# Optimization experiments

Hardware: AMD Instinct MI355X
Metric: run time of the kernel (lower is better)

Reference implementation:

```python
"""Two-layer hybrid bidirectional encoder trunk (interleaved token mixers).

Layer 0: grouped 2-D Fourier token mixing (FNet style) + linear map, then a
         gated MLP with a centred depthwise conv over positions.
Layer 1: differential attention with bidirectional ALiBi, then the same kind of
         gated conv MLP (own weights).
Every sub-layer: adaLN modulation from the conditioning vector c (shift, scale,
gate) and DeepNorm post-normalisation x <- LN(alpha*x + gate*f(mod(x))).

Inputs:  x (BATCH, SEQ, D_MODEL) float32, c (BATCH, D_MODEL) float32, weights.
Output:  (BATCH, SEQ, D_MODEL)
"""
import math
import jax, jax.numpy as jnp
from jax import lax

D_MODEL = 1024
BATCH = 4
SEQ = 4096
DEPTH = 2

N_MIXERS = 2
FNET_GROUPS = 8
FNET_GROUP_DIM = D_MODEL // FNET_GROUPS
DIFF_HEADS = 8
DK = D_MODEL // (2 * DIFF_HEADS)
DV = 2 * DK
QK_WIDTH = DIFF_HEADS * 2 * DK
V_WIDTH = DIFF_HEADS * DV
Q_BLOCK = 128
ALIBI_MAX_BIAS = 8.0
D_FF = 2816
CONV_WIDTH = 3
LN_EPS = 1e-5
ALPHA = (2.0 * DEPTH) ** 0.25
BETA = (8.0 * DEPTH) ** -0.25


def layer_norm(x, g=None, b=None, eps=LN_EPS):
    xf = x.astype(jnp.float32)
    mu = jnp.mean(xf, axis=-1, keepdims=True)
    xc = xf - mu
    var = jnp.mean(jnp.square(xc), axis=-1, keepdims=True)
    y = xc * lax.rsqrt(var + eps)
    if g is not None:
        y = y * g.astype(jnp.float32) + b.astype(jnp.float32)
    return y.astype(x.dtype)


def modulate(x, shift, scale):
    return layer_norm(x) * (1 + scale[:, None, :]) + shift[:, None, :]


def fourier_mixer(h, w_out):
    B, S, D = h.shape
    hg = h.astype(jnp.float32).reshape(B, S, FNET_GROUPS, FNET_GROUP_DIM)
    f = jnp.fft.fft2(hg, axes=(1, 3), norm="ortho").real
    return f.reshape(B, S, D).astype(h.dtype) @ w_out


def diff_attention(h, w_in, lq1, lk1, lq2, lk2, subln_g, w_out, layer_idx):
    B, S, _ = h.shape
    qkv = h @ w_in
    q = qkv[..., :QK_WIDTH].astype(jnp.float32).reshape(B, S, DIFF_HEADS, 2, DK)
    k = qkv[..., QK_WIDTH:2 * QK_WIDTH].astype(jnp.float32).reshape(B, S, DIFF_HEADS, 2, DK)
    v = qkv[..., 2 * QK_WIDTH:].astype(jnp.float32).reshape(B, S, DIFF_HEADS, DV)

    lam_init = 0.8 - 0.6 * math.exp(-0.3 * layer_idx)
    lam = (jnp.exp(jnp.sum(lq1.astype(jnp.float32) * lk1.astype(jnp.float32)))
           - jnp.exp(jnp.sum(lq2.astype(jnp.float32) * lk2.astype(jnp.float32)))
           + lam_init)
    slopes = jnp.exp2(-ALIBI_MAX_BIAS * jnp.arange(1, DIFF_HEADS + 1, dtype=jnp.float32) / DIFF_HEADS)

    nb = S // Q_BLOCK
    qb = q.reshape(B, nb, Q_BLOCK, DIFF_HEADS, 2, DK).transpose(1, 0, 2, 3, 4, 5) * (DK ** -0.5)
    pos_k = jnp.arange(S, dtype=jnp.float32)

    def one_block(args):
        q_blk, blk = args
        pos_q = (blk * Q_BLOCK + jnp.arange(Q_BLOCK)).astype(jnp.float32)
        dist = jnp.abs(pos_q[:, None] - pos_k[None, :])
        bias = -slopes[:, None, None] * dist
        s = jnp.einsum('bqhcd,bkhcd->bhcqk', q_blk, k) + bias[None, :, None]
        p = jax.nn.softmax(s, axis=-1)
        a = p[:, :, 0] - lam * p[:, :, 1]
        return jnp.einsum('bhqk,bkhd->bqhd', a, v)

    o = lax.map(one_block, (qb, jnp.arange(nb)))
    o = o.transpose(1, 0, 2, 3, 4).reshape(B, S, DIFF_HEADS, DV)
    o = o * lax.rsqrt(jnp.mean(jnp.square(o), axis=-1, keepdims=True) + LN_EPS)
    o = o * subln_g.astype(jnp.float32) * (1.0 - lam_init)
    return o.reshape(B, S, V_WIDTH).astype(h.dtype) @ w_out


def conv_gated_ffn(h, w_up, conv_w, conv_b, w_down):
    u = h @ w_up
    up = jnp.pad(u, ((0, 0), (1, 1), (0, 0)))
    u = up[:, :-2] * conv_w[0] + up[:, 1:-1] * conv_w[1] + up[:, 2:] * conv_w[2] + conv_b
    val, gate = u[..., :D_FF], u[..., D_FF:]
    return (jax.nn.gelu(gate, approximate=False) * val) @ w_down


def setup_inputs(seed: int = 0) -> dict:
    key = jax.random.key(seed)
    keys = iter(jax.random.split(key, 64))

    def nrm(shape, scale):
        return jax.random.normal(next(keys), shape, jnp.float32) * scale

    def gain(n):
        return 1.0 + nrm((n,), 0.02)

    d = {}
    d["x"] = nrm((BATCH, SEQ, D_MODEL), 1.0)
    d["c"] = nrm((BATCH, D_MODEL), 1.0)

    def ada(prefix):
        d[prefix + "ada_w"] = nrm((D_MODEL, 6 * D_MODEL), 0.5 * D_MODEL ** -0.5)
        d[prefix + "ada_b"] = nrm((6 * D_MODEL,), 0.01)

    def ln(name):
        d[name + "_g"] = gain(D_MODEL)
        d[name + "_b"] = nrm((D_MODEL,), 0.01)

    def ffn(prefix):
        d[prefix + "ffn_w_up"] = nrm((D_MODEL, 2 * D_FF), BETA * D_MODEL ** -0.5)
        d[prefix + "ffn_conv_w"] = nrm((CONV_WIDTH, 2 * D_FF), CONV_WIDTH ** -0.5)
        d[prefix + "ffn_conv_b"] = nrm((2 * D_FF,), 0.01)
        d[prefix + "ffn_w_down"] = nrm((D_FF, D_MODEL), BETA * D_FF ** -0.5)

    ada("l0_")
    d["l0_fnet_w_out"] = nrm((D_MODEL, D_MODEL), BETA * D_MODEL ** -0.5)
    ln("l0_ln_mix")
    ffn("l0_")
    ln("l0_ln_ffn")

    ada("l1_")
    w_qk = nrm((D_MODEL, 2 * QK_WIDTH), D_MODEL ** -0.5)
    w_v = nrm((D_MODEL, V_WIDTH), BETA * D_MODEL ** -0.5)
    d["l1_attn_w_in"] = jnp.concatenate([w_qk, w_v], axis=1)
    d["l1_attn_lambda_q1"] = nrm((DK,), 0.1)
    d["l1_attn_lambda_k1"] = nrm((DK,), 0.1)
    d["l1_attn_lambda_q2"] = nrm((DK,), 0.1)
    d["l1_attn_lambda_k2"] = nrm((DK,), 0.1)
    d["l1_attn_subln_g"] = gain(DV)
    d["l1_attn_w_out"] = nrm((V_WIDTH, D_MODEL), BETA * V_WIDTH ** -0.5)
    ln("l1_ln_mix")
    ffn("l1_")
    ln("l1_ln_ffn")
    return d


def reference(x, c,
              l0_ada_w, l0_ada_b, l0_fnet_w_out, l0_ln_mix_g, l0_ln_mix_b,
              l0_ffn_w_up, l0_ffn_conv_w, l0_ffn_conv_b, l0_ffn_w_down, l0_ln_ffn_g, l0_ln_ffn_b,
              l1_ada_w, l1_ada_b, l1_attn_w_in, l1_attn_lambda_q1, l1_attn_lambda_k1,
              l1_attn_lambda_q2, l1_attn_lambda_k2, l1_attn_subln_g, l1_attn_w_out,
              l1_ln_mix_g, l1_ln_mix_b,
              l1_ffn_w_up, l1_ffn_conv_w, l1_ffn_conv_b, l1_ffn_w_down, l1_ln_ffn_g, l1_ln_ffn_b):
    ada_w = (l0_ada_w, l1_ada_w)
    ada_b = (l0_ada_b, l1_ada_b)
    ln_mix = ((l0_ln_mix_g, l0_ln_mix_b), (l1_ln_mix_g, l1_ln_mix_b))
    ln_ffn = ((l0_ln_ffn_g, l0_ln_ffn_b), (l1_ln_ffn_g, l1_ln_ffn_b))
    ffn_p = ((l0_ffn_w_up, l0_ffn_conv_w, l0_ffn_conv_b, l0_ffn_w_down),
             (l1_ffn_w_up, l1_ffn_conv_w, l1_ffn_conv_b, l1_ffn_w_down))
    mixer_a_p = ((l0_fnet_w_out,),)
    mixer_b_p = ((l1_attn_w_in, l1_attn_lambda_q1, l1_attn_lambda_k1, l1_attn_lambda_q2,
                  l1_attn_lambda_k2, l1_attn_subln_g, l1_attn_w_out),)

    c_act = jax.nn.silu(c)
    for i in range(DEPTH):
        mod = c_act @ ada_w[i] + ada_b[i]
        sh1, sc1, g1, sh2, sc2, g2 = jnp.split(mod, 6, axis=-1)

        h = modulate(x, sh1, sc1)
        if i % N_MIXERS == 0:
            y = fourier_mixer(h, *mixer_a_p[i // N_MIXERS])
        else:
            y = diff_attention(h, *mixer_b_p[i // N_MIXERS], layer_idx=i)
        x = layer_norm(ALPHA * x + g1[:, None, :] * y, *ln_mix[i])

        h = modulate(x, sh2, sc2)
        y = conv_gated_ffn(h, *ffn_p[i])
        x = layer_norm(ALPHA * x + g2[:, None, :] * y, *ln_ffn[i])
    return x
```

## Files before the change

### kernel.hip

```cpp
#include <hip/hip_runtime.h>
#include <hip/hip_cooperative_groups.h>
#include <cstdio>
#include <cstdint>
namespace cg = cooperative_groups;

#ifndef MK_ONE_LAUNCH
#define MK_ONE_LAUNCH 1
#endif

#define LAS __attribute__((address_space(3)))
typedef unsigned short bf16_t;
typedef short bf16x8 __attribute__((ext_vector_type(8)));
typedef float f32x4 __attribute__((ext_vector_type(4)));
typedef float f32x2 __attribute__((ext_vector_type(2)));
typedef float f32x16 __attribute__((ext_vector_type(16)));
typedef unsigned u32x4 __attribute__((ext_vector_type(4)));
typedef unsigned u32x2 __attribute__((ext_vector_type(2)));

constexpr int NB = 4, SEQ = 4096, DM = 1024, MTOK = NB * SEQ, DFF = 2816, NUP = 2 * DFF, NH = 8;
constexpr float LN_EPS = 1e-5f;
constexpr float ALPHA = 1.4142135623730951f;
constexpr float LAM_INIT = 0.35550906759096926f;
constexpr float C2 = 0.125f * 1.4426950408889634f;
constexpr float LOG2E = 1.4426950408889634f;

constexpr size_t MiB = 1u << 20;
constexpr size_t WS_MODPART = 0;
constexpr size_t WS_MOD = 2 * MiB;
constexpr size_t WS_SCAL = 2 * MiB + 512 * 1024;
constexpr size_t WS_BAR = 2 * MiB + 768 * 1024;
constexpr size_t WS_STATS = 2 * MiB + 896 * 1024;
constexpr size_t WS_UEDGE = 3 * MiB;
constexpr size_t WS_XT = 9 * MiB;
constexpr size_t WS_H = 73 * MiB;
constexpr size_t WS_CS = 105 * MiB;
constexpr size_t WS_UT = 137 * MiB;
constexpr size_t WS_ACT = 105 * MiB;
constexpr size_t WS_QK = 105 * MiB;
constexpr size_t WS_VT = 169 * MiB;
constexpr size_t WS_WCS = 211 * MiB;
constexpr size_t WS_UP0 = 215 * MiB;
constexpr size_t WS_DN0 = 226 * MiB;
constexpr size_t WS_WIN = WS_DN0 + 5632 * 1024;
constexpr size_t WS_WO = WS_WIN + 6 * MiB;
constexpr size_t WS_UP1 = WS_WO + 2 * MiB;
constexpr size_t WS_DN1 = WS_UP1 + 11 * MiB;
constexpr size_t WS_END = WS_DN1 + 5632 * 1024;
static_assert(WS_END <= 256 * MiB, "workspace map");

constexpr int LDS_BYTES = 147456;
constexpr int XCH_OFF = 131072;

__device__ __forceinline__ unsigned f2bf(float f) { unsigned u = __builtin_bit_cast(unsigned, f); return (u + 0x7fffu + ((u >> 16) & 1u)) >> 16; }
__device__ __forceinline__ unsigned pk2(float lo, float hi) { return f2bf(lo) | (f2bf(hi) << 16); }
__device__ __forceinline__ unsigned cvt_pk_bf16(float lo, float hi) { unsigned r; asm volatile("v_cvt_pk_bf16_f32 %0, %1, %2" : "=v"(r) : "v"(lo), "v"(hi)); return r; }
__device__ __forceinline__ float bf2f(short s) { return __builtin_bit_cast(float, ((unsigned)(unsigned short)s) << 16); }
__device__ __forceinline__ float wave_sum(float v) {
#pragma unroll
    for (int o = 1; o < 64; o <<= 1) v += __shfl_xor(v, o);
    return v;
}
__device__ __forceinline__ float max3f(float a, float b, float c) { float r; asm("v_max3_f32 %0, %1, %2, %3" : "=v"(r) : "v"(a), "v"(b), "v"(c)); return r; }
__device__ __forceinline__ float half_swap_max(float m) { auto rr = __builtin_amdgcn_permlane32_swap(__float_as_uint(m), __float_as_uint(m), false, false); return fmaxf(__uint_as_float(rr[0]), __uint_as_float(rr[1])); }
__device__ __forceinline__ float half_swap_sum(float m) { auto rr = __builtin_amdgcn_permlane32_swap(__float_as_uint(m), __float_as_uint(m), false, false); return __uint_as_float(rr[0]) + __uint_as_float(rr[1]); }

__device__ __forceinline__ f32x2 gelu_pk(f32x2 v) {
    const f32x2 av = __builtin_elementwise_abs(v), d = av * 0.2316418882f + 1.0f;
    f32x2 t; t.x = __builtin_amdgcn_rcpf(d.x); t.y = __builtin_amdgcn_rcpf(d.y);
    f32x2 q = t * 0.5307027145f + (-0.7265760135f); q = q * t + 0.7107068705f; q = q * t + (-0.142248368f); q = q * t + 0.127414796f; q = q * t;
    const f32x2 s = (v * v) * (-0.72134752044f);
    f32x2 e; e.x = __builtin_amdgcn_exp2f(s.x); e.y = __builtin_amdgcn_exp2f(s.y);
    const f32x2 m = v * (q * e), r = v - m;
    f32x2 o; o.x = v.x < 0.f ? m.x : r.x; o.y = v.y < 0.f ? m.y : r.y; return o;
}
__device__ __forceinline__ float gelu1(float x) { f32x2 r = gelu_pk((f32x2){x, x}); return r.x; }

constexpr int BM = 256, BK = 64, HALF = 128, HTB = HALF * BK * 2, NXCD = 8, WGM = 8;
__device__ __forceinline__ int lds_byte(int r, int c) { const int st = (r >> 4) * 2 + (c >> 5), rr = r & 15, cc = c & 31, ob = rr * 64 + cc * 2; return st * 1024 + (ob ^ (((ob >> 9) & 1) << 5)); }
__device__ __forceinline__ void stage_rc(int b, int& R, int& C) { const int st = b / 1024, sb = b % 1024, swz = sb ^ (((sb >> 9) & 1) << 5); R = (st >> 1) * 16 + swz / 64; C = (st & 1) * 32 + (swz % 64) / 2; }
__device__ __forceinline__ int perm32(int rho) { const int n = rho >> 4, i = rho & 15; return 8 * (i >> 2) + 4 * n + (i & 3); }

struct Unit { int pm, pn, am, bn; };
struct Gemm { const bf16_t* A; const bf16_t* Bt; int lda, ldb, K; };

struct Order {
    int nM, nN, nwg, G, c, mode;
    __device__ void init(int nM_, int nN_, int G_, int c_, int mode_) { nM = nM_; nN = nN_; nwg = nM * nN; G = G_; c = c_; mode = mode_; }
    __device__ bool next(int i, Unit& u) const {
        const long L = (long)i * G + c; if (L >= nwg) return false;
        int wgid = (int)L; { const int q = nwg / NXCD, r = nwg % NXCD, xcd = wgid % NXCD, off = wgid / NXCD; wgid = (xcd < r ? xcd * (q + 1) : r * (q + 1) + (xcd - r) * q) + off; }
        const int nig = WGM * nN, gid = wgid / nig, fm = gid * WGM, gsz = (nM - fm) < WGM ? (nM - fm) : WGM;
        u.pm = fm + ((wgid % nig) % gsz); u.pn = (wgid % nig) / gsz;
        if (mode == 1) { u.am = u.pm & 15; u.bn = (u.pm >> 4) * 4 + u.pn; }
        else if (mode == 2) { u.am = 8 + u.pm; u.bn = u.pn; }
        else { u.am = u.pm; u.bn = u.pn; }
        return true;
    }
};
struct OrderU {
    int G, c;
    __device__ bool next(int i, Unit& u) const {
        const long L = (long)i * G + c; if (L >= 256) return false;
        const int l = (int)L, pnq = l & 7, pmq = (l >> 3) & 3, part = (l >> 5) & 1, b = l >> 6;
        u.am = part * 4 + pmq; u.bn = b * 16 + part * 8 + pnq; u.pm = u.am; u.pn = u.bn; return true;
    }
};

struct EpiQK {
    static constexpr bool PERM = true;
    bf16_t* O; unsigned* kmax2;
    __device__ __forceinline__ void operator()(f32x4 (&acc)[2][2][4][2], const Unit& u, int wid, int lane) const {
        const int wr = wid >> 2, wc = wid & 3, fr = lane & 15, fq = lane >> 4;
        if (u.pn >= 4) {
            float mx0 = 0.f, mx1 = 0.f;
#pragma unroll
            for (int ai = 0; ai < 2; ++ai)
#pragma unroll
                for (int m = 0; m < 4; ++m)
#pragma unroll
                    for (int bj = 0; bj < 2; ++bj) { const f32x4 v0 = acc[ai][bj][m][0], v1 = acc[ai][bj][m][1];
                        float q = (v0[0] * v0[0] + v0[1] * v0[1]) + (v0[2] * v0[2] + v0[3] * v0[3]) + (v1[0] * v1[0] + v1[1] * v1[1]) + (v1[2] * v1[2] + v1[3] * v1[3]);
                        q += __shfl_xor(q, 16); q += __shfl_xor(q, 32);
                        if (bj == 0) mx0 = fmaxf(mx0, q); else mx1 = fmaxf(mx1, q); }
#pragma unroll
            for (int o = 1; o < 16; o <<= 1) { mx0 = fmaxf(mx0, __shfl_xor(mx0, o)); mx1 = fmaxf(mx1, __shfl_xor(mx1, o)); }
            if (lane == 0) { const int b = u.pm >> 4, hd = 2 * (u.pn - 4);
                atomicMax(kmax2 + ((b * 8 + hd) * 2 + (wc >> 1)) * 2 + (wc & 1), __float_as_uint(mx0));
                atomicMax(kmax2 + ((b * 8 + hd + 1) * 2 + (wc >> 1)) * 2 + (wc & 1), __float_as_uint(mx1)); }
        }
        const float sc = (u.pn < 4) ? C2 : 1.f;
        const int row0 = u.pm * BM + wr * 64 + fr, col0 = u.pn * BM + wc * 32 + 8 * fq;
#pragma unroll
        for (int ai = 0; ai < 2; ++ai)
#pragma unroll
            for (int m = 0; m < 4; ++m) { bf16_t* rowp = O + (size_t)(row0 + ai * HALF + m * 16) * 2048 + col0;
#pragma unroll
                for (int bj = 0; bj < 2; ++bj) { const f32x4 v0 = acc[ai][bj][m][0] * sc, v1 = acc[ai][bj][m][1] * sc;
                    u32x4 w; w.x = cvt_pk_bf16(v0[0], v0[1]); w.y = cvt_pk_bf16(v0[2], v0[3]); w.z = cvt_pk_bf16(v1[0], v1[1]); w.w = cvt_pk_bf16(v1[2], v1[3]);
                    *(u32x4*)(rowp + bj * HALF) = w; } }
    }
};
struct EpiUt {
    static constexpr bool PERM = true;
    bf16_t* O;
    __device__ __forceinline__ void operator()(f32x4 (&acc)[2][2][4][2], const Unit& u, int wid, int lane) const {
        const int wr = wid >> 2, wc = wid & 3, fr = lane & 15, fq = lane >> 4;
        const int b = u.bn >> 4, kk0 = (u.bn & 15) * 256 + wc * 32 + 8 * fq;
        const int c0 = (u.am & 3) * 256 + wr * 64 + fr;
#pragma unroll
        for (int ai = 0; ai < 2; ++ai)
#pragma unroll
            for (int m = 0; m < 4; ++m) { bf16_t* rowp = O + ((size_t)(b * 1024 + c0 + ai * HALF + m * 16)) * 4096 + kk0;
#pragma unroll
                for (int bj = 0; bj < 2; ++bj) { const f32x4 v0 = acc[ai][bj][m][0], v1 = acc[ai][bj][m][1];
                    u32x4 w; w.x = cvt_pk_bf16(v0[0], v0[1]); w.y = cvt_pk_bf16(v0[2], v0[3]); w.z = cvt_pk_bf16(v1[0], v1[1]); w.w = cvt_pk_bf16(v1[2], v1[3]);
                    if (kk0 + bj * HALF == 2048) {
                        bf16_t* p = rowp + bj * HALF;
                        p[1] = (bf16_t)(w.x >> 16); *(unsigned*)(p + 2) = w.y; *(unsigned*)(p + 4) = w.z; *(unsigned*)(p + 6) = w.w;
                    } else *(u32x4*)(rowp + bj * HALF) = w; } }
    }
};
struct EpiVT {
    static constexpr bool PERM = true;
    bf16_t* O;
    __device__ __forceinline__ void operator()(f32x4 (&acc)[2][2][4][2], const Unit& u, int wid, int lane) const {
        const int wr = wid >> 2, wc = wid & 3, fr = lane & 15, fq = lane >> 4;
        const int b = u.bn >> 4, n0 = (u.bn & 15) * 256 + wc * 32 + 8 * fq;
        const int odd = (n0 >> 3) & 1, base16 = n0 & ~15;
        const int d0 = u.pm * 256 + wr * 64 + fr;
#pragma unroll
        for (int ai = 0; ai < 2; ++ai)
#pragma unroll
            for (int m = 0; m < 4; ++m) { bf16_t* rowp = O + ((size_t)(b * 1024 + d0 + ai * HALF + m * 16)) * 4096 + base16;
#pragma unroll
                for (int bj = 0; bj < 2; ++bj) { const f32x4 v0 = acc[ai][bj][m][0], v1 = acc[ai][bj][m][1];
                    u32x2 w0, w1; w0.x = cvt_pk_bf16(v0[0], v0[1]); w0.y = cvt_pk_bf16(v0[2], v0[3]); w1.x = cvt_pk_bf16(v1[0], v1[1]); w1.y = cvt_pk_bf16(v1[2], v1[3]);
                    *(u32x2*)(rowp + bj * HALF + (odd ? 4 : 0)) = w0; *(u32x2*)(rowp + bj * HALF + (odd ? 12 : 8)) = w1; } }
    }
};
struct EpiResid {
    static constexpr bool PERM = false;
    const float* X; float* T; const float* gate;
    __device__ __forceinline__ void operator()(f32x4 (&acc)[2][2][4][2], const Unit& u, int wid, int lane) const {
        const int wr = wid >> 2, wc = wid & 3, fr = lane & 15, fq = lane >> 4;
        const int b = u.pm >> 4, row0 = u.pm * BM + wr * 64 + fr, col0 = u.pn * BM + wc * 32 + 4 * fq;
#pragma unroll
        for (int bj = 0; bj < 2; ++bj)
#pragma unroll
            for (int n = 0; n < 2; ++n) { const int col = col0 + bj * HALF + n * 16; const f32x4 gv = *(const f32x4*)(gate + b * 6144 + col);
#pragma unroll
                for (int ai = 0; ai < 2; ++ai) {
#pragma unroll
                    for (int m = 0; m < 4; ++m) { const size_t off = (size_t)(row0 + ai * HALF + m * 16) * DM + col;
                        const f32x4 xv = *(const f32x4*)(X + off); *(f32x4*)(T + off) = xv * ALPHA + gv * acc[ai][bj][m][n]; }
                    asm volatile("" ::: "memory"); } }
    }
};
struct EpiResidLN {
    static constexpr bool PERM = false;
    const float* X; float* T; const float* gate; const float* stats; const float* lg; const float* lb;
    __device__ __forceinline__ void operator()(f32x4 (&acc)[2][2][4][2], const Unit& u, int wid, int lane) const {
        const int wr = wid >> 2, wc = wid & 3, fr = lane & 15, fq = lane >> 4;
        const int b = u.pm >> 4, row0 = u.pm * BM + wr * 64 + fr, col0 = u.pn * BM + wc * 32 + 4 * fq;
        f32x2 st[2][4];
#pragma unroll
        for (int ai = 0; ai < 2; ++ai)
#pragma unroll
            for (int m = 0; m < 4; ++m) st[ai][m] = *(const f32x2*)(stats + 2 * (size_t)(row0 + ai * HALF + m * 16));
#pragma unroll
        for (int bj = 0; bj < 2; ++bj)
#pragma unroll
            for (int n = 0; n < 2; ++n) { const int col = col0 + bj * HALF + n * 16; const f32x4 gv = *(const f32x4*)(gate + b * 6144 + col);
                const f32x4 lgv = *(const f32x4*)(lg + col), lbv = *(const f32x4*)(lb + col);
#pragma unroll
                for (int ai = 0; ai < 2; ++ai) {
#pragma unroll
                    for (int m = 0; m < 4; ++m) { const size_t off = (size_t)(row0 + ai * HALF + m * 16) * DM + col;
                        const f32x4 xv = *(const f32x4*)(X + off); const f32x4 x1 = (xv - st[ai][m].x) * st[ai][m].y * lgv + lbv;
                        *(f32x4*)(T + off) = x1 * ALPHA + gv * acc[ai][bj][m][n]; }
                    asm volatile("" ::: "memory"); } }
    }
};
__device__ __forceinline__ float dpp_up(float prev_lane0_src, float cur) {
    return __builtin_bit_cast(float, __builtin_amdgcn_update_dpp(__builtin_bit_cast(int, prev_lane0_src), __builtin_bit_cast(int, cur), 0x111, 0xf, 0xf, false)); }
__device__ __forceinline__ float dpp_dn(float next_lane15_src, float cur) {
    return __builtin_bit_cast(float, __builtin_amdgcn_update_dpp(__builtin_bit_cast(int, next_lane15_src), __builtin_bit_cast(int, cur), 0x101, 0xf, 0xf, false)); }
__device__ __forceinline__ float dpp_ror1(float v) { return __builtin_bit_cast(float, __builtin_amdgcn_update_dpp(0, __builtin_bit_cast(int, v), 0x121, 0xf, 0xf, false)); }
__device__ __forceinline__ float dpp_ror15(float v) { return __builtin_bit_cast(float, __builtin_amdgcn_update_dpp(0, __builtin_bit_cast(int, v), 0x12F, 0xf, 0xf, false)); }

struct EpiFFN {
    static constexpr bool PERM = true;
    bf16_t* act; float* uedge; const float* cw; const float* cb; LAS float* xch;
    __device__ __forceinline__ void operator()(f32x4 (&acc)[2][2][4][2], const Unit& u, int wid, int lane) const {
        const int wr = wid >> 2, wc = wid & 3, fr = lane & 15, fq = lane >> 4;
        LAS f32x4* X = (LAS f32x4*)xch;
#pragma unroll
        for (int ai = 0; ai < 2; ++ai)
#pragma unroll
            for (int bj = 0; bj < 2; ++bj)
#pragma unroll
                for (int n = 0; n < 2; ++n) {
                    if (fr == 0)  X[(((((wid * 2 + ai) * 2 + 0) * 2 + bj) * 2 + n) * 4) + fq] = acc[ai][bj][0][n];
                    if (fr == 15) X[(((((wid * 2 + ai) * 2 + 1) * 2 + bj) * 2 + n) * 4) + fq] = acc[ai][bj][3][n];
                }
        {
            const int colb = u.pn * 256 + wc * 32 + 8 * fq;
            if (wr == 0 && fr < 2) {
#pragma unroll
                for (int bj = 0; bj < 2; ++bj)
#pragma unroll
                    for (int n = 0; n < 2; ++n) *(f32x4*)(uedge + (size_t)(u.pm * 4 + fr) * NUP + colb + bj * HALF + 4 * n) = acc[0][bj][0][n];
            }
            if (wr == 1 && fr >= 14) {
#pragma unroll
                for (int bj = 0; bj < 2; ++bj)
#pragma unroll
                    for (int n = 0; n < 2; ++n) *(f32x4*)(uedge + (size_t)(u.pm * 4 + 2 + (fr - 14)) * NUP + colb + bj * HALF + 4 * n) = acc[1][bj][3][n];
            }
        }
        asm volatile("s_waitcnt lgkmcnt(0)\n\ts_barrier" ::: "memory");
        const int ch0 = u.pn * 128 + wc * 32 + 8 * fq;
#pragma unroll
        for (int n = 0; n < 2; ++n) {
            const int ch = ch0 + 4 * n;
            const f32x4 wv0 = *(const f32x4*)(cw + ch), wv1 = *(const f32x4*)(cw + NUP + ch), wv2 = *(const f32x4*)(cw + 2 * NUP + ch), bv = *(const f32x4*)(cb + ch);
            const f32x4 wg0 = *(const f32x4*)(cw + DFF + ch), wg1 = *(const f32x4*)(cw + NUP + DFF + ch), wg2 = *(const f32x4*)(cw + 2 * NUP + DFF + ch), bg = *(const f32x4*)(cb + DFF + ch);
#pragma unroll
            for (int ai = 0; ai < 2; ++ai) {
                const bool has_prev = !(wr == 0 && ai == 0), has_next = !(wr == 1 && ai == 1);
                const int pw = (wr == 1) ? wid - 4 : wid + 4, pai = (wr == 1) ? ai : 0;
                const int nw = (wr == 0) ? wid + 4 : wid - 4, nai = (wr == 0) ? ai : 1;
                f32x4 pv = (f32x4){0.f, 0.f, 0.f, 0.f}, pg = pv, nv = pv, ng = pv;
                if (has_prev) { pv = X[(((((pw * 2 + pai) * 2 + 1) * 2 + 0) * 2 + n) * 4) + fq]; pg = X[(((((pw * 2 + pai) * 2 + 1) * 2 + 1) * 2 + n) * 4) + fq]; }
                if (has_next) { nv = X[(((((nw * 2 + nai) * 2 + 0) * 2 + 0) * 2 + n) * 4) + fq]; ng = X[(((((nw * 2 + nai) * 2 + 0) * 2 + 1) * 2 + n) * 4) + fq]; }
#pragma unroll
                for (int m = 0; m < 4; ++m) {
                    const f32x4 cv = acc[ai][0][m][n], cg = acc[ai][1][m][n];
                    f32x4 uv, ug, dv, dg;
#pragma unroll
                    for (int e = 0; e < 4; ++e) {
                        const float xv = (m == 0) ? pv[e] : dpp_ror1(pv[e]), xg = (m == 0) ? pg[e] : dpp_ror1(pg[e]);
                        uv[e] = dpp_up(xv, cv[e]); ug[e] = dpp_up(xg, cg[e]);
                        const float yv = (m == 3) ? nv[e] : dpp_ror15(acc[ai][0][m + 1 > 3 ? 3 : m + 1][n][e]), yg = (m == 3) ? ng[e] : dpp_ror15(acc[ai][1][m + 1 > 3 ? 3 : m + 1][n][e]);
                        dv[e] = dpp_dn(yv, cv[e]); dg[e] = dpp_dn(yg, cg[e]);
                    }
                    const f32x4 val = wv0 * uv + wv1 * cv + wv2 * dv + bv;
                    const f32x4 gat = wg0 * ug + wg1 * cg + wg2 * dg + bg;
                    const f32x2 g01 = gelu_pk((f32x2){gat[0], gat[1]}), g23 = gelu_pk((f32x2){gat[2], gat[3]});
                    f32x4 r; r.x = __uint_as_float(cvt_pk_bf16(g01.x * val[0], g01.y * val[1])); r.y = __uint_as_float(cvt_pk_bf16(g23.x * val[2], g23.y * val[3])); r.z = 0.f; r.w = 0.f;
                    acc[ai][0][m][n] = r;
                    pv = cv; pg = cg;
                }
            }
        }
        const int row0 = u.pm * BM + wr * 64 + fr;
#pragma unroll
        for (int ai = 0; ai < 2; ++ai)
#pragma unroll
            for (int m = 0; m < 4; ++m) {
                u32x4 w; w.x = __float_as_uint(acc[ai][0][m][0].x); w.y = __float_as_uint(acc[ai][0][m][0].y); w.z = __float_as_uint(acc[ai][0][m][1].x); w.w = __float_as_uint(acc[ai][0][m][1].y);
                *(u32x4*)(act + (size_t)(row0 + ai * HALF + m * 16) * DFF + ch0) = w;
            }
    }
};

template <class Epi, class Sched>
__device__ __forceinline__ void gemm_phase(LAS unsigned char* lds, const Gemm g, const Sched& S, const Epi& E) {
    const int tid = threadIdx.x, wid = __builtin_amdgcn_readfirstlane(tid >> 6), lane = tid & 63, wr = wid >> 2, wc = wid & 3, fr = lane & 15, fq = lane >> 4;
    const int K = g.K, nt = K / BK;
    unsigned voffA[2], voffB[2];
#pragma unroll
    for (int i = 0; i < 2; ++i) { int R, C; stage_rc(tid * 16 + i * 8192, R, C); const int Rb = Epi::PERM ? ((R & ~31) + perm32(R & 31)) : R;
        voffA[i] = (unsigned)(R * g.lda + C) * 2u; voffB[i] = (unsigned)(Rb * g.ldb + C) * 2u; }
    const size_t kstep = (size_t)(BK * 2);
    const size_t hA = (size_t)HALF * g.lda * 2, hB = (size_t)HALF * g.ldb * 2, tA = 2 * hA, tB = 2 * hB;
    const unsigned ldsw = (unsigned)wid * 1024u;
    const int aoff = lds_byte(wr * 64 + fr, fq * 8), boff = lds_byte(wc * 32 + fr, fq * 8);
#define PG8_SA(b, h) (((b) * 2 + (h)) * HTB)
#define PG8_SB(b, h) ((4 + (b) * 2 + (h)) * HTB)
#define PG8_STAGE(bufoff, gbase, voff) do { _Pragma("unroll") for (int _i = 0; _i < 2; ++_i) \
        __builtin_amdgcn_global_load_lds((const unsigned*)((const char*)(gbase) + (voff)[_i]), (LAS unsigned*)(lds + (bufoff) + ldsw + _i * 8192), 16, 0, 0); } while (0)
#define PG8_LDA(dst, b, h) do { _Pragma("unroll") for (int m = 0; m < 4; ++m) _Pragma("unroll") for (int k = 0; k < 2; ++k) dst[m][k] = *(const LAS bf16x8*)(lds + PG8_SA(b, h) + aoff + m * 2048 + k * 1024); } while (0)
#define PG8_LDB(dst, b, h) do { _Pragma("unroll") for (int n = 0; n < 2; ++n) _Pragma("unroll") for (int k = 0; k < 2; ++k) dst[n][k] = *(const LAS bf16x8*)(lds + PG8_SB(b, h) + boff + n * 2048 + k * 1024); } while (0)
#define PG8_MMA(ai, bj, At, Bt) do { __builtin_amdgcn_s_setprio(1); _Pragma("unroll") for (int m = 0; m < 4; ++m) _Pragma("unroll") for (int n = 0; n < 2; ++n) _Pragma("unroll") for (int k = 0; k < 2; ++k) \
        acc[ai][bj][m][n] = __builtin_amdgcn_mfma_f32_16x16x32_bf16(Bt[n][k], At[m][k], acc[ai][bj][m][n], 0, 0, 0); __builtin_amdgcn_s_setprio(0); } while (0)
#define PG8_WAIT_V(n) asm volatile("s_waitcnt vmcnt(" #n ")" ::: "memory")
#define PG8_WAIT_L(n) asm volatile("s_waitcnt lgkmcnt(" #n ")" ::: "memory")
#define PG8_BAR __builtin_amdgcn_s_barrier()
#define PG8_SCHED __builtin_amdgcn_sched_barrier(0)
    Unit cur, nxt; int ui = 0;
    if (!S.next(0, cur)) return;
    f32x4 acc[2][2][4][2];
#pragma unroll
    for (int a = 0; a < 2; ++a)
#pragma unroll
        for (int b = 0; b < 2; ++b)
#pragma unroll
            for (int m = 0; m < 4; ++m)
#pragma unroll
                for (int n = 0; n < 2; ++n) acc[a][b][m][n] = (f32x4){0.f, 0.f, 0.f, 0.f};
    bf16x8 At[4][2], B0[2][2], B1[2][2];
    const char* cA = (const char*)g.A + (size_t)cur.am * tA; const char* cB = (const char*)g.Bt + (size_t)cur.bn * tB;
    PG8_STAGE(PG8_SB(0, 0), cB, voffB); PG8_STAGE(PG8_SB(0, 1), cB + hB, voffB); PG8_STAGE(PG8_SA(0, 0), cA, voffA); PG8_STAGE(PG8_SA(0, 1), cA + hA, voffA);
    if (wr == 1) PG8_BAR;
    PG8_WAIT_V(2); PG8_BAR;
    PG8_STAGE(PG8_SB(1, 0), cB + kstep, voffB); PG8_STAGE(PG8_SA(1, 0), cA + kstep, voffA); PG8_STAGE(PG8_SB(1, 1), cB + hB + kstep, voffB);
    PG8_WAIT_V(6); PG8_BAR;
    for (;;) {
        const bool has_next = S.next(ui + 1, nxt);
        const char* nA = has_next ? (const char*)g.A + (size_t)nxt.am * tA : cA; const char* nB = has_next ? (const char*)g.Bt + (size_t)nxt.bn * tB : cB;
        for (int t = 0; t < nt; t += 2) {
            const bool last = (t == nt - 2);
            const char* a1 = cA + (size_t)(t + 1) * kstep;
            const char* a2 = last ? nA : cA + (size_t)(t + 2) * kstep; const char* b2 = last ? nB : cB + (size_t)(t + 2) * kstep;
            const char* a3 = a2 + kstep; const char* b3 = b2 + kstep;
            PG8_LDB(B0, 0, 0); PG8_LDB(B1, 0, 1); PG8_SCHED; PG8_LDA(At, 0, 0); PG8_STAGE(PG8_SA(1, 1), a1 + hA, voffA);
            PG8_WAIT_V(8); PG8_WAIT_L(0); PG8_BAR; PG8_MMA(0, 0, At, B0); PG8_MMA(0, 1, At, B1); PG8_BAR; PG8_SCHED;
            PG8_LDA(At, 0, 1); PG8_STAGE(PG8_SB(0, 0), b2, voffB); PG8_STAGE(PG8_SB(0, 1), b2 + hB, voffB); PG8_STAGE(PG8_SA(0, 0), a2, voffA);
            PG8_WAIT_V(8); PG8_WAIT_L(0); PG8_BAR; PG8_MMA(1, 0, At, B0); PG8_MMA(1, 1, At, B1); PG8_BAR; PG8_SCHED;
            PG8_LDB(B0, 1, 0); PG8_LDB(B1, 1, 1); PG8_SCHED; PG8_LDA(At, 1, 0); PG8_STAGE(PG8_SA(0, 1), a2 + hA, voffA);
            PG8_WAIT_V(8); PG8_WAIT_L(0); PG8_BAR; PG8_MMA(0, 0, At, B0); PG8_MMA(0, 1, At, B1); PG8_BAR; PG8_SCHED;
            PG8_LDA(At, 1, 1); PG8_STAGE(PG8_SB(1, 0), b3, voffB); PG8_STAGE(PG8_SB(1, 1), b3 + hB, voffB); PG8_STAGE(PG8_SA(1, 0), a3, voffA);
            PG8_WAIT_V(8); PG8_WAIT_L(0); PG8_BAR; PG8_MMA(1, 0, At, B0); PG8_MMA(1, 1, At, B1); PG8_BAR; PG8_SCHED;
        }
        if (wr == 0) PG8_BAR;
        E(acc, cur, wid, lane);
        if (!has_next) break;
#pragma unroll
        for (int a = 0; a < 2; ++a)
#pragma unroll
            for (int b = 0; b < 2; ++b)
#pragma unroll
                for (int m = 0; m < 4; ++m)
#pragma unroll
                    for (int n = 0; n < 2; ++n) acc[a][b][m][n] = (f32x4){0.f, 0.f, 0.f, 0.f};
        cur = nxt; cA = nA; cB = nB; ++ui;
        if (wr == 1) PG8_BAR;
    }
    PG8_WAIT_V(0);
    PG8_BAR;
#undef PG8_SA
#undef PG8_SB
#undef PG8_STAGE
#undef PG8_LDA
#undef PG8_LDB
#undef PG8_MMA
#undef PG8_WAIT_V
#undef PG8_WAIT_L
#undef PG8_BAR
#undef PG8_SCHED
}

template <int MODE> __device__ __forceinline__ int wrow(int n) {
    if (MODE == 0) return n;
    return n < DFF ? (n / 128) * 256 + (n % 128) : ((n - DFF) / 128) * 256 + 128 + ((n - DFF) % 128);
}
template <int MODE> __device__ __forceinline__ void transpose_item(const float* W, int K, int N, bf16_t* WT, LAS float* scr, int item, int lane) {
    const int nblk = N / 32, kb = item / nblk, nb = item % nblk, k0 = 64 * kb, n0 = 32 * nb;
#pragma unroll
    for (int i = 0; i < 32; ++i) { const int kk = 2 * i + (lane >> 5); scr[kk * 33 + (lane & 31)] = W[(size_t)(k0 + kk) * N + n0 + (lane & 31)]; }
    asm volatile("s_waitcnt lgkmcnt(0)" ::: "memory");
    const int c = lane & 7;
#pragma unroll
    for (int j = 0; j < 4; ++j) { const int n = (lane >> 3) + 8 * j; const LAS float* s = scr + (8 * c) * 33 + n;
        u32x4 o; o.x = pk2(s[0 * 33], s[1 * 33]); o.y = pk2(s[2 * 33], s[3 * 33]); o.z = pk2(s[4 * 33], s[5 * 33]); o.w = pk2(s[6 * 33], s[7 * 33]);
        *(u32x4*)(WT + (size_t)wrow<MODE>(n0 + n) * K + k0 + 8 * c) = o; }
    asm volatile("s_waitcnt lgkmcnt(0)" ::: "memory");
}

__device__ __forceinline__ void row_load(const float* p, int lane, f32x4 (&v)[4]) {
#pragma unroll
    for (int j = 0; j < 4; ++j) v[j] = *(const f32x4*)(p + 256 * j + 4 * lane);
}
__device__ __forceinline__ void row_stats(const f32x4 (&v)[4], float& mean, float& rstd) {
    float s = 0.f;
#pragma unroll
    for (int j = 0; j < 4; ++j) s += (v[j].x + v[j].y) + (v[j].z + v[j].w);
    mean = wave_sum(s) * (1.f / DM); float s2 = 0.f;
#pragma unroll
    for (int j = 0; j < 4; ++j) { const f32x4 d = v[j] - mean; s2 += (d.x * d.x + d.y * d.y) + (d.z * d.z + d.w * d.w); }
// ... 346 lines not shown
        __syncthreads();
        const float* x = a.in[0];
        for (int p = gw; p < NB * 2049; p += NGW) {
            const int b = p / 2049, n = p % 2049;
            f32x4 v[4], sh[4], sc[4]; float mean, rstd;
#pragma unroll
            for (int j = 0; j < 4; ++j) { sh[j] = *(const LAS f32x4*)(lmod + b * 2048 + 256 * j + 4 * lane); sc[j] = *(const LAS f32x4*)(lmod + b * 2048 + 1024 + 256 * j + 4 * lane); }
            row_load(x + (size_t)(b * SEQ + n) * DM, lane, v); row_stats(v, mean, rstd);
#pragma unroll
            for (int j = 0; j < 4; ++j) v[j] = (v[j] - mean) * rstd * (sc[j] + 1.f) + sh[j];
            if (n == 0 || n == 2048) { row_store_bf16(hbuf + (size_t)(b * SEQ + n) * DM, lane, v); }
            else {
                f32x4 v2[4]; row_load(x + (size_t)(b * SEQ + SEQ - n) * DM, lane, v2); row_stats(v2, mean, rstd);
#pragma unroll
                for (int j = 0; j < 4; ++j) { v2[j] = (v2[j] - mean) * rstd * (sc[j] + 1.f) + sh[j]; const f32x4 s = v[j] + v2[j], d = v[j] - v2[j]; v[j] = s; v2[j] = d; }
                row_store_bf16(hbuf + (size_t)(b * SEQ + n) * DM, lane, v); row_store_bf16(hbuf + (size_t)(b * SEQ + 2048 + n) * DM, lane, v2);
            }
        }
    }
    SEAM(1);
    if (IN(2)) {
        Gemm g{Wcs, hbuf, DM, DM, DM}; OrderU S{G, (int)blockIdx.x}; EpiUt E{Ut};
        gemm_phase<EpiUt, OrderU>(lds, g, S, E);
        for (int it = gw; it < 4096; it += NGW) { const int b = it >> 10, c = it & 1023;
            const bf16_t* hr = hbuf + (size_t)(b * SEQ + 2048) * DM + lane * 16; const bf16_t* wr_ = Wcs + (size_t)c * DM + lane * 16;
            const bf16x8 h0 = *(const bf16x8*)hr, h1 = *(const bf16x8*)(hr + 8), w0 = *(const bf16x8*)wr_, w1 = *(const bf16x8*)(wr_ + 8);
            float s = 0.f;
#pragma unroll
            for (int e = 0; e < 8; ++e) s += bf2f(h0[e]) * bf2f(w0[e]) + bf2f(h1[e]) * bf2f(w1[e]);
            s = wave_sum(s);
            if (lane == 0) Ut[(size_t)(b * 1024 + c) * 4096 + 2048] = (bf16_t)f2bf(s); }
    }
    SEAM(2);
    if (IN(3)) {
        Gemm g{Cs, Ut, 4096, 4096, 4096}; Order S; S.init(64, 4, G, (int)blockIdx.x, 1); EpiResid E{a.in[0], xt, mod + 0 * 24576 + 2 * 1024};
        gemm_phase<EpiResid, Order>(lds, g, S, E);
    }
    SEAM(3);
#define ROWPASS(LNG, LNB, MODL, KSH, KSC) do { \
        const float* lg_ = (LNG); const float* lb_ = (LNB); f32x4 gg[4], bb[4]; \
        _Pragma("unroll") for (int j = 0; j < 4; ++j) { gg[j] = *(const f32x4*)(lg_ + 256 * j + 4 * lane); bb[j] = *(const f32x4*)(lb_ + 256 * j + 4 * lane); } \
        for (int m0 = gw; m0 < MTOK; m0 += 4 * NGW) { f32x4 v[4][4]; float mean[4], rstd[4]; \
            _Pragma("unroll") for (int q = 0; q < 4; ++q) { const int m = m0 + q * NGW; if (m < MTOK) row_load(xt + (size_t)m * DM, lane, v[q]); } \
            _Pragma("unroll") for (int q = 0; q < 4; ++q) row_stats(v[q], mean[q], rstd[q]); \
            _Pragma("unroll") for (int q = 0; q < 4; ++q) { const int m = m0 + q * NGW; if (m < MTOK) { \
                if (lane == 0) *(f32x2*)(rstats + 2 * (size_t)m) = (f32x2){mean[q], rstd[q]}; \
                _Pragma("unroll") for (int j = 0; j < 4; ++j) v[q][j] = (v[q][j] - mean[q]) * rstd[q] * gg[j] + bb[j]; } } \
            _Pragma("unroll") for (int q = 0; q < 4; ++q) row_stats(v[q], mean[q], rstd[q]); \
            _Pragma("unroll") for (int q = 0; q < 4; ++q) { const int m = m0 + q * NGW; if (m < MTOK) { const float* mb_ = mod + (MODL) * 24576 + (m >> 12) * 6144; \
                _Pragma("unroll") for (int j = 0; j < 4; ++j) { const f32x4 sc = *(const f32x4*)(mb_ + (KSC) * 1024 + 256 * j + 4 * lane), sh = *(const f32x4*)(mb_ + (KSH) * 1024 + 256 * j + 4 * lane); \
                    v[q][j] = (v[q][j] - mean[q]) * rstd[q] * (sc + 1.f) + sh; } \
                row_store_bf16(hbuf + (size_t)m * DM, lane, v[q]); } } } } while (0)
#define FFN_UP(WUP, CW, CB) do { Gemm g{hbuf, (WUP), DM, DM, DM}; Order S; S.init(64, 22, G, (int)blockIdx.x, 0); \
        EpiFFN E{act, uedge, (CW), (CB), (LAS float*)(lds + XCH_OFF)}; gemm_phase<EpiFFN, Order>(lds, g, S, E); } while (0)
#define FFN_FIX(CW, CB) do { const float* cw_ = (CW); const float* cb_ = (CB); \
        for (int it = blockIdx.x * 512 + tid; it < 60 * DFF; it += G * 512) { const int bd = it / DFF, ch = it % DFF, pm = (bd / 15) * 16 + (bd % 15); \
            const int cv_ = (ch >> 7) * 256 + (ch & 127), cg_ = cv_ + 128; \
            const float* e0 = uedge + (size_t)(pm * 4) * NUP; const float* e1 = uedge + (size_t)((pm + 1) * 4) * NUP; \
            const float w0v = cw_[ch], w1v = cw_[NUP + ch], w2v = cw_[2 * NUP + ch], bv = cb_[ch]; \
            const float w0g = cw_[DFF + ch], w1g = cw_[NUP + DFF + ch], w2g = cw_[2 * NUP + DFF + ch], bg = cb_[DFF + ch]; \
            const float a254v = e0[2 * NUP + cv_], a255v = e0[3 * NUP + cv_], b0v = e1[cv_], b1v = e1[NUP + cv_]; \
            const float a254g = e0[2 * NUP + cg_], a255g = e0[3 * NUP + cg_], b0g = e1[cg_], b1g = e1[NUP + cg_]; \
            const float vA = w0v * a254v + w1v * a255v + w2v * b0v + bv, gA = w0g * a254g + w1g * a255g + w2g * b0g + bg; \
            const float vB = w0v * a255v + w1v * b0v + w2v * b1v + bv, gB = w0g * a255g + w1g * b0g + w2g * b1g + bg; \
            const size_t rA = (size_t)(pm * 256 + 255); \
            act[rA * DFF + ch] = (bf16_t)f2bf(gelu1(gA) * vA); act[(rA + 1) * DFF + ch] = (bf16_t)f2bf(gelu1(gB) * vB); } } while (0)
#define FFN_FIX_OWN(S, CW, CB) do { const float* cw_ = (CW); const float* cb_ = (CB); Unit fu_; \
        for (int i_ = 0; (S).next(i_, fu_); ++i_) { const int pm = fu_.pm; \
            for (int ch = tid; ch < DFF; ch += 512) { const int cv_ = (ch >> 7) * 256 + (ch & 127), cg_ = cv_ + 128; \
                const float w0v = cw_[ch], w1v = cw_[NUP + ch], w2v = cw_[2 * NUP + ch], bv = cb_[ch]; \
                const float w0g = cw_[DFF + ch], w1g = cw_[NUP + DFF + ch], w2g = cw_[2 * NUP + DFF + ch], bg = cb_[DFF + ch]; \
                const float* em = uedge + (size_t)(pm * 4) * NUP; \
                if ((pm & 15) != 0) { const float* ep = em - (size_t)4 * NUP;      \
                    const float vB = w0v * ep[3 * NUP + cv_] + w1v * em[cv_] + w2v * em[NUP + cv_] + bv, gB = w0g * ep[3 * NUP + cg_] + w1g * em[cg_] + w2g * em[NUP + cg_] + bg; \
                    act[(size_t)(pm * 256) * DFF + ch] = (bf16_t)f2bf(gelu1(gB) * vB); } \
                if ((pm & 15) != 15) { const float* en = em + (size_t)4 * NUP;     \
                    const float vA = w0v * em[2 * NUP + cv_] + w1v * em[3 * NUP + cv_] + w2v * en[cv_] + bv, gA = w0g * em[2 * NUP + cg_] + w1g * em[3 * NUP + cg_] + w2g * en[cg_] + bg; \
                    act[(size_t)(pm * 256 + 255) * DFF + ch] = (bf16_t)f2bf(gelu1(gA) * vA); } } } \
        asm volatile("s_waitcnt vmcnt(0)" ::: "memory"); __syncthreads(); } while (0)
#define FFN_DOWN(WDN, MODL, LNG, LNB, CW, CB) do { Gemm g{act, (WDN), DFF, DFF, DFF}; Order S; S.init(64, 4, G, (int)blockIdx.x, 0); \
        FFN_FIX_OWN(S, CW, CB); \
        EpiResidLN E{xt, xt, mod + (MODL) * 24576 + 5 * 1024, rstats, (LNG), (LNB)}; gemm_phase<EpiResidLN, Order>(lds, g, S, E); } while (0)

    if (IN(4)) ROWPASS(a.in[5], a.in[6], 0, 3, 4);
    SEAM(4);
    if (IN(5)) FFN_UP(Wup0, a.in[8], a.in[9]);
    if (IN(5) && IN(7)) xcd_barrier(xbar);
    if (IN(7)) FFN_DOWN(Wdn0, 0, a.in[5], a.in[6], a.in[8], a.in[9]);
    SEAM(7);
    if (IN(8)) ROWPASS(a.in[11], a.in[12], 1, 0, 1);
    SEAM(8);
    if (IN(9)) {
        { Gemm g{hbuf, Win, DM, DM, DM}; Order S; S.init(64, 8, G, (int)blockIdx.x, 0); EpiQK E{QKb, ctr + 16}; gemm_phase<EpiQK, Order>(lds, g, S, E); }
        { Gemm g{Win, hbuf, DM, DM, DM}; Order S; S.init(4, 64, G, (int)blockIdx.x, 2); EpiVT E{VTb}; gemm_phase<EpiVT, Order>(lds, g, S, E); }
    }
    SEAM(9);
    if (IN(10)) attn_phase(lds, QKb, VTb, hbuf, ctr, a.in[20], lamp);
    SEAM(10);
    if (IN(11)) { Gemm g{hbuf, Wo, DM, DM, DM}; Order S; S.init(64, 4, G, (int)blockIdx.x, 0); EpiResidLN E{xt, xt, mod + 1 * 24576 + 2 * 1024, rstats, a.in[11], a.in[12]}; gemm_phase<EpiResidLN, Order>(lds, g, S, E); }
    SEAM(11);
    if (IN(12)) ROWPASS(a.in[22], a.in[23], 1, 3, 4);
    SEAM(12);
    if (IN(13)) FFN_UP(Wup1, a.in[25], a.in[26]);
    if (IN(13) && IN(15)) xcd_barrier(xbar);
    if (IN(15)) FFN_DOWN(Wdn1, 1, a.in[22], a.in[23], a.in[25], a.in[26]);
    SEAM(15);
    if (IN(16)) {
        const float* lg_ = a.in[28]; const float* lb_ = a.in[29]; f32x4 gg[4], bb[4];
#pragma unroll
        for (int j = 0; j < 4; ++j) { gg[j] = *(const f32x4*)(lg_ + 256 * j + 4 * lane); bb[j] = *(const f32x4*)(lb_ + 256 * j + 4 * lane); }
        for (int m0 = gw; m0 < MTOK; m0 += 4 * NGW) { f32x4 v[4][4]; float mean[4], rstd[4];
#pragma unroll
            for (int q = 0; q < 4; ++q) { const int m = m0 + q * NGW; if (m < MTOK) row_load(xt + (size_t)m * DM, lane, v[q]); }
#pragma unroll
            for (int q = 0; q < 4; ++q) row_stats(v[q], mean[q], rstd[q]);
#pragma unroll
            for (int q = 0; q < 4; ++q) { const int m = m0 + q * NGW; if (m < MTOK) {
#pragma unroll
                for (int j = 0; j < 4; ++j) *(f32x4*)(a.out + (size_t)m * DM + 256 * j + 4 * lane) = (v[q][j] - mean[q]) * rstd[q] * gg[j] + bb[j]; } } }
    }
}

extern "C" void kernel_launch(void* const* d_in, const int* in_sizes, int n_in, void* d_out, int out_size, void* d_ws, size_t ws_size, hipStream_t stream) {
    static int grid = 0;
    if (grid == 0) {
        if (n_in != 30 || out_size != MTOK * DM || ws_size < WS_END) { fprintf(stderr, "kernel_launch: unexpected shapes (n_in %d, out %d, ws %zu)\n", n_in, out_size, ws_size); grid = -1; return; }
        int dev = 0, cus = 0, per_cu = 0;
        hipGetDevice(&dev); hipDeviceGetAttribute(&cus, hipDeviceAttributeMultiprocessorCount, dev);
        if (hipFuncSetAttribute((const void*)mk_fwd, hipFuncAttributeMaxDynamicSharedMemorySize, LDS_BYTES) != hipSuccess) { fprintf(stderr, "kernel_launch: hipFuncSetAttribute failed\n"); grid = -1; return; }
        if (hipOccupancyMaxActiveBlocksPerMultiprocessor(&per_cu, (const void*)mk_fwd, 512, LDS_BYTES) != hipSuccess || per_cu < 1) { fprintf(stderr, "kernel_launch: occupancy query says %d\n", per_cu); per_cu = 1; }
        (void)hipGetLastError();
        grid = cus * 1;
        if (grid <= 0) grid = 256;
    }
    if (grid < 0) return;
    Args a{};
    for (int i = 0; i < 30; ++i) a.in[i] = (const float*)d_in[i];
    a.out = (float*)d_out; a.ws = (unsigned char*)d_ws;
#if MK_ONE_LAUNCH
    if (hipMemsetAsync((char*)d_ws + WS_BAR, 0, 16384, stream) != hipSuccess) { fprintf(stderr, "kernel_launch: memset failed\n"); return; }
    a.ph_lo = 0; a.ph_hi = N_PHASES;
    void* args[] = {&a};
    hipError_t e = hipLaunchCooperativeKernel((const void*)mk_fwd, dim3(grid), dim3(512), args, LDS_BYTES, stream);
    if (e != hipSuccess) fprintf(stderr, "kernel_launch: cooperative launch failed: %s (grid %d)\n", hipGetErrorString(e), grid);
#else
    for (int p = 0; p < N_PHASES; ++p) {
        a.ph_lo = p; a.ph_hi = p + 1;
        hipLaunchKernelGGL(mk_fwd, dim3(grid), dim3(512), LDS_BYTES, stream, a);
    }
#endif
}
```

Baseline: 1.515 ms.

## Prefetch conv weights into LDS for FFN epilogue; restore separate seam-fix phase

Adds a per-unit prefetch hook to GEMM epilogues. The FFN up-projection epilogue now loads its conv weights and biases into a double-buffered LDS region with global_load_lds during the next tile's mainloop, instead of reading them from global memory inside the epilogue. It also replaces the per-XCD owned boundary fix (done inside FFN_DOWN after an XCD barrier) with a separate global FFN_FIX phase between full-grid seams. This trades the XCD-local sync for two grid-wide seams, and it grows LDS use slightly.

After: 1.506 ms. Within noise of the previous version (-0.6%).

```diff
diff --git a/kernel.hip b/kernel.hip
--- a/kernel.hip
+++ b/kernel.hip
@@ -48,7 +48,8 @@
 constexpr size_t WS_END = WS_DN1 + 5632 * 1024;
 static_assert(WS_END <= 256 * MiB, "workspace map");
 
-constexpr int LDS_BYTES = 147456;
+constexpr int LDS_BYTES = 151552;
+constexpr int CWL_OFF = 139392;
 constexpr int XCH_OFF = 131072;
 
 __device__ __forceinline__ unsigned f2bf(float f) { unsigned u = __builtin_bit_cast(unsigned, f); return (u + 0x7fffu + ((u >> 16) & 1u)) >> 16; }
@@ -107,9 +108,10 @@
 };
 
 struct EpiQK {
+    __device__ __forceinline__ void prefetch(const Unit&, int, int, int) const {}
     static constexpr bool PERM = true;
     bf16_t* O; unsigned* kmax2;
-    __device__ __forceinline__ void operator()(f32x4 (&acc)[2][2][4][2], const Unit& u, int wid, int lane) const {
+    __device__ __forceinline__ void operator()(f32x4 (&acc)[2][2][4][2], const Unit& u, int wid, int lane, int par) const {
         const int wr = wid >> 2, wc = wid & 3, fr = lane & 15, fq = lane >> 4;
         if (u.pn >= 4) {
             float mx0 = 0.f, mx1 = 0.f;
@@ -141,9 +143,10 @@
     }
 };
 struct EpiUt {
+    __device__ __forceinline__ void prefetch(const Unit&, int, int, int) const {}
     static constexpr bool PERM = true;
     bf16_t* O;
-    __device__ __forceinline__ void operator()(f32x4 (&acc)[2][2][4][2], const Unit& u, int wid, int lane) const {
+    __device__ __forceinline__ void operator()(f32x4 (&acc)[2][2][4][2], const Unit& u, int wid, int lane, int par) const {
         const int wr = wid >> 2, wc = wid & 3, fr = lane & 15, fq = lane >> 4;
         const int b = u.bn >> 4, kk0 = (u.bn & 15) * 256 + wc * 32 + 8 * fq;
         const int c0 = (u.am & 3) * 256 + wr * 64 + fr;
@@ -161,9 +164,10 @@
     }
 };
 struct EpiVT {
+    __device__ __forceinline__ void prefetch(const Unit&, int, int, int) const {}
     static constexpr bool PERM = true;
     bf16_t* O;
-    __device__ __forceinline__ void operator()(f32x4 (&acc)[2][2][4][2], const Unit& u, int wid, int lane) const {
+    __device__ __forceinline__ void operator()(f32x4 (&acc)[2][2][4][2], const Unit& u, int wid, int lane, int par) const {
         const int wr = wid >> 2, wc = wid & 3, fr = lane & 15, fq = lane >> 4;
         const int b = u.bn >> 4, n0 = (u.bn & 15) * 256 + wc * 32 + 8 * fq;
         const int odd = (n0 >> 3) & 1, base16 = n0 & ~15;
@@ -179,9 +183,10 @@
     }
 };
 struct EpiResid {
+    __device__ __forceinline__ void prefetch(const Unit&, int, int, int) const {}
     static constexpr bool PERM = false;
     const float* X; float* T; const float* gate;
-    __device__ __forceinline__ void operator()(f32x4 (&acc)[2][2][4][2], const Unit& u, int wid, int lane) const {
+    __device__ __forceinline__ void operator()(f32x4 (&acc)[2][2][4][2], const Unit& u, int wid, int lane, int par) const {
         const int wr = wid >> 2, wc = wid & 3, fr = lane & 15, fq = lane >> 4;
         const int b = u.pm >> 4, row0 = u.pm * BM + wr * 64 + fr, col0 = u.pn * BM + wc * 32 + 4 * fq;
 #pragma unroll
@@ -197,9 +202,10 @@
     }
 };
 struct EpiResidLN {
+    __device__ __forceinline__ void prefetch(const Unit&, int, int, int) const {}
     static constexpr bool PERM = false;
     const float* X; float* T; const float* gate; const float* stats; const float* lg; const float* lb;
-    __device__ __forceinline__ void operator()(f32x4 (&acc)[2][2][4][2], const Unit& u, int wid, int lane) const {
+    __device__ __forceinline__ void operator()(f32x4 (&acc)[2][2][4][2], const Unit& u, int wid, int lane, int par) const {
         const int wr = wid >> 2, wc = wid & 3, fr = lane & 15, fq = lane >> 4;
         const int b = u.pm >> 4, row0 = u.pm * BM + wr * 64 + fr, col0 = u.pn * BM + wc * 32 + 4 * fq;
         f32x2 st[2][4];
@@ -230,8 +236,13 @@
 
 struct EpiFFN {
     static constexpr bool PERM = true;
-    bf16_t* act; float* uedge; const float* cw; const float* cb; LAS float* xch;
-    __device__ __forceinline__ void operator()(f32x4 (&acc)[2][2][4][2], const Unit& u, int wid, int lane) const {
+    bf16_t* act; float* uedge; const float* cw; const float* cb; LAS float* xch; LAS unsigned char* wl;
+    __device__ __forceinline__ void prefetch(const Unit& u, int wid, int lane, int par) const {
+        if (wid < 4) { const int a0 = 2 * wid + (lane >> 5);
+            const float* src = ((a0 & 3) == 3 ? cb : cw + (a0 & 3) * NUP) + (a0 >> 2) * DFF + u.pn * 128 + 4 * (lane & 31);
+            __builtin_amdgcn_global_load_lds((const unsigned*)src, (LAS unsigned*)(wl + par * 4096 + wid * 1024), 16, 0, 0); }
+    }
+    __device__ __forceinline__ void operator()(f32x4 (&acc)[2][2][4][2], const Unit& u, int wid, int lane, int par) const {
         const int wr = wid >> 2, wc = wid & 3, fr = lane & 15, fq = lane >> 4;
         LAS f32x4* X = (LAS f32x4*)xch;
 #pragma unroll
@@ -262,9 +273,9 @@
         const int ch0 = u.pn * 128 + wc * 32 + 8 * fq;
 #pragma unroll
         for (int n = 0; n < 2; ++n) {
-            const int ch = ch0 + 4 * n;
-            const f32x4 wv0 = *(const f32x4*)(cw + ch), wv1 = *(const f32x4*)(cw + NUP + ch), wv2 = *(const f32x4*)(cw + 2 * NUP + ch), bv = *(const f32x4*)(cb + ch);
-            const f32x4 wg0 = *(const f32x4*)(cw + DFF + ch), wg1 = *(const f32x4*)(cw + NUP + DFF + ch), wg2 = *(const f32x4*)(cw + 2 * NUP + DFF + ch), bg = *(const f32x4*)(cb + DFF + ch);
+            const LAS float* W = (const LAS float*)(wl + par * 4096) + wc * 32 + 8 * fq + 4 * n;
+            const f32x4 wv0 = *(const LAS f32x4*)(W), wv1 = *(const LAS f32x4*)(W + 128), wv2 = *(const LAS f32x4*)(W + 256), bv = *(const LAS f32x4*)(W + 384);
+            const f32x4 wg0 = *(const LAS f32x4*)(W + 512), wg1 = *(const LAS f32x4*)(W + 640), wg2 = *(const LAS f32x4*)(W + 768), bg = *(const LAS f32x4*)(W + 896);
 #pragma unroll
             for (int ai = 0; ai < 2; ++ai) {
                 const bool has_prev = !(wr == 0 && ai == 0), has_next = !(wr == 1 && ai == 1);
@@ -341,6 +352,7 @@
                 for (int n = 0; n < 2; ++n) acc[a][b][m][n] = (f32x4){0.f, 0.f, 0.f, 0.f};
     bf16x8 At[4][2], B0[2][2], B1[2][2];
     const char* cA = (const char*)g.A + (size_t)cur.am * tA; const char* cB = (const char*)g.Bt + (size_t)cur.bn * tB;
+    E.prefetch(cur, wid, lane, 0);
     PG8_STAGE(PG8_SB(0, 0), cB, voffB); PG8_STAGE(PG8_SB(0, 1), cB + hB, voffB); PG8_STAGE(PG8_SA(0, 0), cA, voffA); PG8_STAGE(PG8_SA(0, 1), cA + hA, voffA);
     if (wr == 1) PG8_BAR;
     PG8_WAIT_V(2); PG8_BAR;
@@ -364,8 +376,9 @@
             PG8_WAIT_V(8); PG8_WAIT_L(0); PG8_BAR; PG8_MMA(1, 0, At, B0); PG8_MMA(1, 1, At, B1); PG8_BAR; PG8_SCHED;
         }
         if (wr == 0) PG8_BAR;
-        E(acc, cur, wid, lane);
+        E(acc, cur, wid, lane, ui & 1);
         if (!has_next) break;
+        E.prefetch(nxt, wid, lane, (ui + 1) & 1);
 #pragma unroll
         for (int a = 0; a < 2; ++a)
 #pragma unroll
@@ -818,7 +831,7 @@
                     v[q][j] = (v[q][j] - mean[q]) * rstd[q] * (sc + 1.f) + sh; } \
                 row_store_bf16(hbuf + (size_t)m * DM, lane, v[q]); } } } } while (0)
 #define FFN_UP(WUP, CW, CB) do { Gemm g{hbuf, (WUP), DM, DM, DM}; Order S; S.init(64, 22, G, (int)blockIdx.x, 0); \
-        EpiFFN E{act, uedge, (CW), (CB), (LAS float*)(lds + XCH_OFF)}; gemm_phase<EpiFFN, Order>(lds, g, S, E); } while (0)
+        EpiFFN E{act, uedge, (CW), (CB), (LAS float*)(lds + XCH_OFF), lds + CWL_OFF}; gemm_phase<EpiFFN, Order>(lds, g, S, E); } while (0)
 #define FFN_FIX(CW, CB) do { const float* cw_ = (CW); const float* cb_ = (CB); \
         for (int it = blockIdx.x * 512 + tid; it < 60 * DFF; it += G * 512) { const int bd = it / DFF, ch = it % DFF, pm = (bd / 15) * 16 + (bd % 15); \
             const int cv_ = (ch >> 7) * 256 + (ch & 127), cg_ = cv_ + 128; \
@@ -831,28 +844,16 @@
             const float vB = w0v * a255v + w1v * b0v + w2v * b1v + bv, gB = w0g * a255g + w1g * b0g + w2g * b1g + bg; \
             const size_t rA = (size_t)(pm * 256 + 255); \
             act[rA * DFF + ch] = (bf16_t)f2bf(gelu1(gA) * vA); act[(rA + 1) * DFF + ch] = (bf16_t)f2bf(gelu1(gB) * vB); } } while (0)
-#define FFN_FIX_OWN(S, CW, CB) do { const float* cw_ = (CW); const float* cb_ = (CB); Unit fu_; \
-        for (int i_ = 0; (S).next(i_, fu_); ++i_) { const int pm = fu_.pm; \
-            for (int ch = tid; ch < DFF; ch += 512) { const int cv_ = (ch >> 7) * 256 + (ch & 127), cg_ = cv_ + 128; \
-                const float w0v = cw_[ch], w1v = cw_[NUP + ch], w2v = cw_[2 * NUP + ch], bv = cb_[ch]; \
-                const float w0g = cw_[DFF + ch], w1g = cw_[NUP + DFF + ch], w2g = cw_[2 * NUP + DFF + ch], bg = cb_[DFF + ch]; \
-                const float* em = uedge + (size_t)(pm * 4) * NUP; \
-                if ((pm & 15) != 0) { const float* ep = em - (size_t)4 * NUP;      \
-                    const float vB = w0v * ep[3 * NUP + cv_] + w1v * em[cv_] + w2v * em[NUP + cv_] + bv, gB = w0g * ep[3 * NUP + cg_] + w1g * em[cg_] + w2g * em[NUP + cg_] + bg; \
-                    act[(size_t)(pm * 256) * DFF + ch] = (bf16_t)f2bf(gelu1(gB) * vB); } \
-                if ((pm & 15) != 15) { const float* en = em + (size_t)4 * NUP;     \
-                    const float vA = w0v * em[2 * NUP + cv_] + w1v * em[3 * NUP + cv_] + w2v * en[cv_] + bv, gA = w0g * em[2 * NUP + cg_] + w1g * em[3 * NUP + cg_] + w2g * en[cg_] + bg; \
-                    act[(size_t)(pm * 256 + 255) * DFF + ch] = (bf16_t)f2bf(gelu1(gA) * vA); } } } \
-        asm volatile("s_waitcnt vmcnt(0)" ::: "memory"); __syncthreads(); } while (0)
-#define FFN_DOWN(WDN, MODL, LNG, LNB, CW, CB) do { Gemm g{act, (WDN), DFF, DFF, DFF}; Order S; S.init(64, 4, G, (int)blockIdx.x, 0); \
-        FFN_FIX_OWN(S, CW, CB); \
+#define FFN_DOWN(WDN, MODL, LNG, LNB) do { Gemm g{act, (WDN), DFF, DFF, DFF}; Order S; S.init(64, 4, G, (int)blockIdx.x, 0); \
         EpiResidLN E{xt, xt, mod + (MODL) * 24576 + 5 * 1024, rstats, (LNG), (LNB)}; gemm_phase<EpiResidLN, Order>(lds, g, S, E); } while (0)
 
     if (IN(4)) ROWPASS(a.in[5], a.in[6], 0, 3, 4);
     SEAM(4);
     if (IN(5)) FFN_UP(Wup0, a.in[8], a.in[9]);
-    if (IN(5) && IN(7)) xcd_barrier(xbar);
-    if (IN(7)) FFN_DOWN(Wdn0, 0, a.in[5], a.in[6], a.in[8], a.in[9]);
+    SEAM(5);
+    if (IN(6)) FFN_FIX(a.in[8], a.in[9]);
+    SEAM(6);
+    if (IN(7)) FFN_DOWN(Wdn0, 0, a.in[5], a.in[6]);
     SEAM(7);
     if (IN(8)) ROWPASS(a.in[11], a.in[12], 1, 0, 1);
     SEAM(8);
@@ -868,8 +869,10 @@
     if (IN(12)) ROWPASS(a.in[22], a.in[23], 1, 3, 4);
     SEAM(12);
     if (IN(13)) FFN_UP(Wup1, a.in[25], a.in[26]);
-    if (IN(13) && IN(15)) xcd_barrier(xbar);
-    if (IN(15)) FFN_DOWN(Wdn1, 1, a.in[22], a.in[23], a.in[25], a.in[26]);
+    SEAM(13);
+    if (IN(14)) FFN_FIX(a.in[25], a.in[26]);
+    SEAM(14);
+    if (IN(15)) FFN_DOWN(Wdn1, 1, a.in[22], a.in[23]);
     SEAM(15);
     if (IN(16)) {
         const float* lg_ = a.in[28]; const float* lb_ = a.in[29]; f32x4 gg[4], bb[4];
```
